# Optimization experiments

Measured on AMD Instinct MI355X. Metric: run time of the kernel, lower is better.

Reference implementation:

```python
"""One inference step of a hybrid decoder trunk (DEPTH layers) for a prompt group and a sample group sharing the same weights.

Per layer (pre-norm, plain residual adds):
  h = RMSNorm(x); u = h @ w_in  (single combined input projection, columns partitioned among head groups)
    group A (POOL_WIDTH ch, 4 channel groups): causal multi-scale mean pooling over trailing windows 2/4/8/16
        minus the token itself, per-group linear map, per-channel scale
    group B (CONV_CH ch): Conformer conv module: GLU -> causal depthwise conv (width 31) -> LayerNorm over channels
        -> swish; its final pointwise projection is the B-rows of the shared output projection
  x = x + concat(A, B) @ w_out
  x = x + CrossAttn(RMSNorm(x), memory K/V)   (4 heads, 256 memory tokens, memory RMS-normalised)
  x = x + SwiGLU(RMSNorm(x))
Final RMSNorm.

Inputs:
  x_prompt (BATCH, SEQ, D_MODEL)          positions 0..SEQ-1
  x_sample (DEC_BATCH, DEC_SEQ, D_MODEL)  positions PAST_LEN..PAST_LEN+DEC_SEQ-1
  mem_prompt (BATCH, N_MEM, D_MODEL)
  state_pool (DEPTH, DEC_BATCH, POOL_HIST, POOL_WIDTH)   last 15 pooling-input rows
  state_conv (DEPTH, DEC_BATCH, CONV_HIST, CONV_CH)      last 30 depthwise-conv-input rows
  cache_mem_k, cache_mem_v (DEPTH, DEC_BATCH, N_MEM, MEM_HEADS, MEM_HEAD_DIM)
  weights (leading DEPTH axis except g_final)
Outputs (tuple):
  y_prompt (BATCH, SEQ, D_MODEL), y_sample (DEC_BATCH, DEC_SEQ, D_MODEL),
  new_state_pool_prompt (DEPTH, BATCH, POOL_HIST, POOL_WIDTH), new_state_pool_sample (DEPTH, DEC_BATCH, POOL_HIST, POOL_WIDTH),
  new_state_conv_prompt (DEPTH, BATCH, CONV_HIST, CONV_CH), new_state_conv_sample (DEPTH, DEC_BATCH, CONV_HIST, CONV_CH),
  new_cache_mem_k_prompt, new_cache_mem_v_prompt (DEPTH, BATCH, N_MEM, MEM_HEADS, MEM_HEAD_DIM)
"""
import math
import jax, jax.numpy as jnp
from jax import lax

D_MODEL = 1024
BATCH = 8
SEQ = 2048
DEPTH = 1
DEC_BATCH = 128
DEC_SEQ = 1
PAST_LEN = 16384

MIX = D_MODEL
POOL_WIDTH = MIX // 2
POOL_WINDOWS = (2, 4, 8, 16)
POOL_GROUPS = len(POOL_WINDOWS)
POOL_GROUP_W = POOL_WIDTH // POOL_GROUPS
POOL_HIST = max(POOL_WINDOWS) - 1
CONV_CH = MIX - POOL_WIDTH
CONV_K = 31
CONV_HIST = CONV_K - 1
IN_COLS = POOL_WIDTH + 2 * CONV_CH
N_MEM = 256
MEM_HEADS = 4
MEM_HEAD_DIM = D_MODEL // MEM_HEADS
D_FF = -(-8 * D_MODEL // (3 * 256)) * 256
EPS = 1e-6


def rmsnorm(x, g):
    xf = x.astype(jnp.float32)
    y = xf * lax.rsqrt(jnp.mean(xf * xf, axis=-1, keepdims=True) + EPS)
    return (y * g.astype(jnp.float32)).astype(x.dtype)


def pool_mixer(a_ext, start_pos, w_map, b_map, scale):
    B, T, C = a_ext.shape
    L = T - POOL_HIST
    af = a_ext.astype(jnp.float32)
    csum = jnp.concatenate([jnp.zeros((B, 1, C), jnp.float32), jnp.cumsum(af, axis=1)], axis=1)
    pos = start_pos + jnp.arange(L)
    outs = []
    for g, w in enumerate(POOL_WINDOWS):
        sl = slice(g * POOL_GROUP_W, (g + 1) * POOL_GROUP_W)
        cg = csum[..., sl]
        win_sum = cg[:, POOL_HIST + 1:] - cg[:, POOL_HIST + 1 - w: POOL_HIST + 1 - w + L]
        cnt = jnp.minimum(w, pos + 1).astype(jnp.float32)[None, :, None]
        outs.append(win_sum / cnt - af[:, POOL_HIST:, sl])
    d = jnp.concatenate(outs, axis=-1).reshape(B, L, POOL_GROUPS, POOL_GROUP_W)
    y = jnp.einsum('blgc,gcd->blgd', d, w_map.astype(jnp.float32)).reshape(B, L, C)
    y = (y + b_map.astype(jnp.float32)) * scale.astype(jnp.float32)
    return y.astype(a_ext.dtype)


def conv_mixer(g_ext, w_dw, b_dw, ln_g, ln_b):
    y = lax.conv_general_dilated(g_ext, w_dw[:, None, :], window_strides=(1,), padding='VALID',
                                 dimension_numbers=('NWC', 'WIO', 'NWC'), feature_group_count=CONV_CH)
    yf = (y + b_dw).astype(jnp.float32)
    mu = jnp.mean(yf, axis=-1, keepdims=True)
    var = jnp.mean(jnp.square(yf - mu), axis=-1, keepdims=True)
    yn = (yf - mu) * lax.rsqrt(var + EPS) * ln_g.astype(jnp.float32) + ln_b.astype(jnp.float32)
    return jax.nn.silu(yn).astype(g_ext.dtype)


def mem_kv(mem, g_mem, w_k, w_v):
    B = mem.shape[0]
    m = rmsnorm(mem, g_mem)
    k = (m @ w_k).reshape(B, N_MEM, MEM_HEADS, MEM_HEAD_DIM)
    v = (m @ w_v).reshape(B, N_MEM, MEM_HEADS, MEM_HEAD_DIM)
    return k, v


def cross_attn(h, k, v, w_q, w_o):
    B, L, _ = h.shape
    q = (h @ w_q).reshape(B, L, MEM_HEADS, MEM_HEAD_DIM)
    s = jnp.einsum('blhd,bmhd->bhlm', q, k).astype(jnp.float32) / math.sqrt(MEM_HEAD_DIM)
    p = jax.nn.softmax(s, axis=-1).astype(v.dtype)
    o = jnp.einsum('bhlm,bmhd->blhd', p, v).reshape(B, L, D_MODEL)
    return o @ w_o


def layer(x, pool_hist, conv_hist, start_pos, mk, mv, g_mix, w_in, pool_map_w, pool_map_b, pool_scale,
          conv_dw_w, conv_dw_b, conv_ln_g, conv_ln_b, w_out, g_attn, w_q, w_o, g_ffn, w_gate, w_up, w_down):
    h = rmsnorm(x, g_mix)
    u = h @ w_in
    a = u[..., :POOL_WIDTH]
    val = u[..., POOL_WIDTH:POOL_WIDTH + CONV_CH]
    gate = u[..., POOL_WIDTH + CONV_CH:]
    glu = val * jax.nn.sigmoid(gate)
    a_ext = jnp.concatenate([pool_hist, a], axis=1)
    g_ext = jnp.concatenate([conv_hist, glu], axis=1)
    ya = pool_mixer(a_ext, start_pos, pool_map_w, pool_map_b, pool_scale)
    yb = conv_mixer(g_ext, conv_dw_w, conv_dw_b, conv_ln_g, conv_ln_b)
    x = x + jnp.concatenate([ya, yb], axis=-1) @ w_out
    x = x + cross_attn(rmsnorm(x, g_attn), mk, mv, w_q, w_o)
    h = rmsnorm(x, g_ffn)
    x = x + (jax.nn.silu(h @ w_gate) * (h @ w_up)) @ w_down
    return x, a_ext[:, -POOL_HIST:], g_ext[:, -CONV_HIST:]


def setup_inputs(seed: int = 0) -> dict:
    key = jax.random.key(seed)
    ks = jax.random.split(key, 32)
    f32 = jnp.float32

    def nrm(k, shape, scale=1.0):
        return jax.random.normal(k, shape, f32) * scale

    def gain(k, shape):
        return 1.0 + 0.05 * jax.random.normal(k, shape, f32)

    return {
        "x_prompt": nrm(ks[0], (BATCH, SEQ, D_MODEL)),
        "x_sample": nrm(ks[1], (DEC_BATCH, DEC_SEQ, D_MODEL)),
        "mem_prompt": nrm(ks[2], (BATCH, N_MEM, D_MODEL)),
        "state_pool": nrm(ks[3], (DEPTH, DEC_BATCH, POOL_HIST, POOL_WIDTH)),
        "state_conv": nrm(ks[4], (DEPTH, DEC_BATCH, CONV_HIST, CONV_CH), 0.5),
        "cache_mem_k": nrm(ks[5], (DEPTH, DEC_BATCH, N_MEM, MEM_HEADS, MEM_HEAD_DIM)),
        "cache_mem_v": nrm(ks[6], (DEPTH, DEC_BATCH, N_MEM, MEM_HEADS, MEM_HEAD_DIM)),
        "g_mix": gain(ks[7], (DEPTH, D_MODEL)),
        "w_in": nrm(ks[8], (DEPTH, D_MODEL, IN_COLS), D_MODEL ** -0.5),
        "pool_map_w": nrm(ks[9], (DEPTH, POOL_GROUPS, POOL_GROUP_W, POOL_GROUP_W), POOL_GROUP_W ** -0.5),
        "pool_map_b": nrm(ks[10], (DEPTH, POOL_WIDTH), 0.02),
        "pool_scale": gain(ks[11], (DEPTH, POOL_WIDTH)),
        "conv_dw_w": nrm(ks[12], (DEPTH, CONV_K, CONV_CH), CONV_K ** -0.5),
        "conv_dw_b": nrm(ks[13], (DEPTH, CONV_CH), 0.02),
        "conv_ln_g": gain(ks[14], (DEPTH, CONV_CH)),
        "conv_ln_b": nrm(ks[15], (DEPTH, CONV_CH), 0.02),
        "w_out": nrm(ks[16], (DEPTH, MIX, D_MODEL), MIX ** -0.5),
        "g_attn": gain(ks[17], (DEPTH, D_MODEL)),
        "g_mem": gain(ks[18], (DEPTH, D_MODEL)),
        "w_q": nrm(ks[19], (DEPTH, D_MODEL, D_MODEL), D_MODEL ** -0.5),
        "w_k": nrm(ks[20], (DEPTH, D_MODEL, D_MODEL), D_MODEL ** -0.5),
        "w_v": nrm(ks[21], (DEPTH, D_MODEL, D_MODEL), D_MODEL ** -0.5),
        "w_o": nrm(ks[22], (DEPTH, D_MODEL, D_MODEL), D_MODEL ** -0.5),
        "g_ffn": gain(ks[23], (DEPTH, D_MODEL)),
        "w_gate": nrm(ks[24], (DEPTH, D_MODEL, D_FF), D_MODEL ** -0.5),
        "w_up": nrm(ks[25], (DEPTH, D_MODEL, D_FF), D_MODEL ** -0.5),
        "w_down": nrm(ks[26], (DEPTH, D_FF, D_MODEL), D_FF ** -0.5),
        "g_final": gain(ks[27], (D_MODEL,)),
    }


def reference(x_prompt, x_sample, mem_prompt, state_pool, state_conv, cache_mem_k, cache_mem_v,
              g_mix, w_in, pool_map_w, pool_map_b, pool_scale, conv_dw_w, conv_dw_b, conv_ln_g, conv_ln_b,
              w_out, g_attn, g_mem, w_q, w_k, w_v, w_o, g_ffn, w_gate, w_up, w_down, g_final):
    xp, xs = x_prompt, x_sample
    pool_p, pool_s, conv_p, conv_s, mk_p, mv_p = [], [], [], [], [], []
    for l in range(DEPTH):
        shared = (g_mix[l], w_in[l], pool_map_w[l], pool_map_b[l], pool_scale[l], conv_dw_w[l], conv_dw_b[l],
                  conv_ln_g[l], conv_ln_b[l], w_out[l], g_attn[l], w_q[l], w_o[l], g_ffn[l], w_gate[l], w_up[l],
                  w_down[l])
        mk, mv = mem_kv(mem_prompt, g_mem[l], w_k[l], w_v[l])
        zp = jnp.zeros((xp.shape[0], POOL_HIST, POOL_WIDTH), xp.dtype)
        zc = jnp.zeros((xp.shape[0], CONV_HIST, CONV_CH), xp.dtype)
        xp, hp, cp = layer(xp, zp, zc, 0, mk, mv, *shared)
        xs, hs, cs = layer(xs, state_pool[l], state_conv[l], PAST_LEN, cache_mem_k[l], cache_mem_v[l], *shared)
        pool_p.append(hp); pool_s.append(hs); conv_p.append(cp); conv_s.append(cs)
        mk_p.append(mk); mv_p.append(mv)
    y_prompt = rmsnorm(xp, g_final)
    y_sample = rmsnorm(xs, g_final)
    return (y_prompt, y_sample, jnp.stack(pool_p), jnp.stack(pool_s), jnp.stack(conv_p), jnp.stack(conv_s),
            jnp.stack(mk_p), jnp.stack(mv_p))
```

## Files before the change

kernel.hip:

```cpp
#include <hip/hip_runtime.h>
#include <hip/hip_cooperative_groups.h>
#include <cstdio>
#include <cstdint>
namespace cg = cooperative_groups;
namespace pg8 {
#define PG8_LAS __attribute__((address_space(3)))
typedef unsigned short bf16_t;
typedef short bf16x8 __attribute__((ext_vector_type(8)));
typedef float f32x4 __attribute__((ext_vector_type(4)));
typedef unsigned u32x4 __attribute__((ext_vector_type(4)));
constexpr int BM = 256, BK = 64, HALF = 128, HTB = HALF * BK * 2  , STAGE_BYTES = 8 * HTB, NXCD = 8, WGM = 8;

__host__ __device__ __forceinline__ int lds_byte(int r, int c) { const int st = (r >> 4) * 2 + (c >> 5), rr = r & 15, cc = c & 31, ob = rr * 64 + cc * 2; return st * 1024 + (ob ^ (((ob >> 9) & 1) << 5)); }
__host__ __device__ __forceinline__ void stage_rc(int b, int& R, int& C) { const int st = b / 1024, sb = b % 1024, swz = sb ^ (((sb >> 9) & 1) << 5); R = (st >> 1) * 16 + swz / 64; C = (st & 1) * 32 + (swz % 64) / 2; }
__host__ __device__ __forceinline__ int perm32(int rho) { const int n = rho >> 4, i = rho & 15; return 8 * (i >> 2) + 4 * n + (i & 3); }

struct Unit { int pm, pn; };
struct Gemm { const bf16_t* A; const bf16_t* Bt; int M, N, K; };

struct StaticOrder {
    int nM, nN, nwg, G, c;
    __host__ __device__ void init(int M, int N, int G_, int c_) { nM = M / BM; nN = N / BM; nwg = nM * nN; G = G_; c = c_; }
    __host__ __device__ bool next(int i, Unit& u) const {
        const long L = (long)i * G + c; if (L >= nwg) return false;
// ... 360 lines not shown
            float v[15];
#pragma unroll
            for (int j = 0; j < 15; ++j) v[j] = spool[(size_t)(b * 15 + j) * 512 + ch];
            const int w = 2 << (ch >> 7); float sacc = 0.f;
#pragma unroll
            for (int j = 0; j < 15; ++j) { if (j >= 1) a.out[O_PS + (size_t)(b * 15 + j - 1) * 512 + ch] = v[j]; if (j >= 16 - w) sacc += v[j]; }
            HP[e] = sacc;
        }
    }
}

template <bool PAIR, class Fn>
__device__ __forceinline__ void skinny(const bf16* A, const bf16* Bt, int K, int nColBlk, int c, int G, LAS float* red, int tid, const Fn& fn) {
    const int lane = tid & 63, wave = __builtin_amdgcn_readfirstlane(tid >> 6), fr = lane & 15, fq = lane >> 4;
    const int nItems = nColBlk * 4, kw = K >> 3;
    for (int it = c; it < nItems; it += G) {
        const int rb = it & 3, cb = it >> 2;
        const int n0 = PAIR ? ((cb >> 3) * 256 + (cb & 7) * 16) : cb * 16;
        const bf16* ap = A + (size_t)(32 * rb + fr) * K + wave * kw + 8 * fq;
        const bf16* bp = Bt + (size_t)(n0 + fr) * K + wave * kw + 8 * fq;
        f32x4 c00 = {0.f, 0.f, 0.f, 0.f}, c01 = c00, c10 = c00, c11 = c00;
        for (int ks = 0; ks < kw; ks += 32) {
            const bf16x8 b0 = *(const bf16x8*)(bp + ks), a0 = *(const bf16x8*)(ap + ks), a1 = *(const bf16x8*)(ap + (size_t)16 * K + ks);
            c00 = __builtin_amdgcn_mfma_f32_16x16x32_bf16(b0, a0, c00, 0, 0, 0); c01 = __builtin_amdgcn_mfma_f32_16x16x32_bf16(b0, a1, c01, 0, 0, 0);
            if (PAIR) { const bf16x8 b1 = *(const bf16x8*)(bp + (size_t)128 * K + ks);
                c10 = __builtin_amdgcn_mfma_f32_16x16x32_bf16(b1, a0, c10, 0, 0, 0); c11 = __builtin_amdgcn_mfma_f32_16x16x32_bf16(b1, a1, c11, 0, 0, 0); }
        }
        LAS float* rw = red + wave * 1024;
        *(LAS f32x4*)(rw + fr * 16 + 4 * fq) = c00; *(LAS f32x4*)(rw + (16 + fr) * 16 + 4 * fq) = c01;
        if (PAIR) { *(LAS f32x4*)(rw + 512 + fr * 16 + 4 * fq) = c10; *(LAS f32x4*)(rw + 512 + (16 + fr) * 16 + 4 * fq) = c11; }
        __syncthreads();
        float v0 = 0.f, v1 = 0.f;
#pragma unroll
        for (int w = 0; w < 8; ++w) { v0 += red[w * 1024 + tid]; if (PAIR) v1 += red[w * 1024 + 512 + tid]; }
        fn(32 * rb + (tid >> 4), cb * 16 + (tid & 15), cb, v0, v1);
        __syncthreads();
    }
}
__device__ __forceinline__ float red16(float s) { s += __shfl_xor(s, 1); s += __shfl_xor(s, 2); s += __shfl_xor(s, 4); s += __shfl_xor(s, 8); return s; }
__device__ __forceinline__ float rstd_s(const float* p, int row, int ci) {
    const float* q = p + row * 64 + ci; return 1.0f / sqrtf(red16((q[0] + q[16]) + (q[32] + q[48])) * (1.0f / DM) + EPS);
}
struct SkRaw { float* O; int ld; __device__ __forceinline__ void operator()(int row, int col, int, float v0, float) const { O[(size_t)row * ld + col] = v0; } };
template <bool RES_BF16> struct SkRes { const void* resid; bf16* xb; float* ssq;
    __device__ __forceinline__ void operator()(int row, int col, int cb, float v0, float) const {
        const size_t off = (size_t)row * DM + col; const float r = RES_BF16 ? bf2f(((const bf16*)resid)[off]) : ((const float*)resid)[off];
        const float x = r + v0; xb[off] = (bf16)f2bf(x);
        const float ss = red16(x * x); if ((col & 15) == 0) ssq[row * 64 + cb] = ss; } };
struct SkQ { const float* ssq; bf16* Q; __device__ __forceinline__ void operator()(int row, int col, int, float v0, float) const {
        const float rs = rstd_s(ssq, row, col & 15) * QSCALE; Q[(size_t)row * DM + col] = (bf16)f2bf(v0 * rs); } };
struct SkGU { const float* ssq; bf16* F; __device__ __forceinline__ void operator()(int row, int col, int, float v0, float v1) const {
        const float rs = rstd_s(ssq, row, col & 15); const float g = v0 * rs; F[(size_t)row * FF + col] = (bf16)f2bf(g * sigm(g) * (v1 * rs)); } };

constexpr int MX_YC = 0, MX_D = 65536, MX_DSTRIDE = 1040;
template <int W> __device__ __forceinline__ void pool_half(const bf16* AP, int b, int t0, int r0, int tid, LAS unsigned char* lds) {
    float in[16 + W - 1];
#pragma unroll
    for (int i = 0; i < 16 + W - 1; ++i) { const int t = t0 + r0 - (W - 1) + i; const int tt = t < 0 ? 0 : t; const float v = bf2f(AP[(size_t)(b * SEQ + tt) * 512 + tid]); in[i] = t >= 0 ? v : 0.f; }
#pragma unroll
    for (int r = 0; r < 16; ++r) { float s = 0.f;
#pragma unroll
        for (int j = 0; j < W; ++j) s += in[r + j];
        const int t = t0 + r0 + r; const int cnt = (t + 1 < W) ? (t + 1) : W;
        const float d = s / (float)cnt - in[r + W - 1];
        *(LAS bf16*)(lds + MX_D + (r0 + r) * MX_DSTRIDE + tid * 2) = (bf16)f2bf(d); }
}
__device__ __forceinline__ void mixer_finish(const Args& a, LAS unsigned char* lds, int crow0, int tid, int lane, int wave) {
    bf16* C = (bf16*)(a.ws + WS_C);
    const LAS float* yc = (const LAS float*)(lds + MX_YC);
    { const f32x4 g0 = *(const f32x4*)(a.in[14] + lane * 8), g1 = *(const f32x4*)(a.in[14] + lane * 8 + 4), b0 = *(const f32x4*)(a.in[15] + lane * 8), b1 = *(const f32x4*)(a.in[15] + lane * 8 + 4);
#pragma unroll
      for (int i = 0; i < 4; ++i) { const int r = 4 * wave + i;
        const f32x4 y0 = *(const LAS f32x4*)(yc + r * 512 + lane * 8), y1 = *(const LAS f32x4*)(yc + r * 512 + lane * 8 + 4);
        const float mu = wave_sum((y0.x + y0.y) + (y0.z + y0.w) + (y1.x + y1.y) + (y1.z + y1.w)) * (1.0f / 512.0f);
        const f32x4 d0 = y0 - mu, d1 = y1 - mu;
        const float var = wave_sum((d0.x * d0.x + d0.y * d0.y) + (d0.z * d0.z + d0.w * d0.w) + (d1.x * d1.x + d1.y * d1.y) + (d1.z * d1.z + d1.w * d1.w)) * (1.0f / 512.0f);
        const float rs = 1.0f / sqrtf(var + EPS);
        f32x4 n0 = d0 * rs * g0 + b0, n1 = d1 * rs * g1 + b1;
#pragma unroll
        for (int j = 0; j < 4; ++j) { n0[j] = n0[j] * sigm(n0[j]); n1[j] = n1[j] * sigm(n1[j]); }
        u32x4 o; o.x = pk2(n0.x, n0.y); o.y = pk2(n0.z, n0.w); o.z = pk2(n1.x, n1.y); o.w = pk2(n1.z, n1.w);
        *(u32x4*)(C + (size_t)(crow0 + r) * DM + 512 + lane * 8) = o; } }
    { const int g = wave >> 1, nh = wave & 1, fr = lane & 15, fq = lane >> 4;
      const bf16* WT = (const bf16*)(a.ws + WS_WMAP) + (size_t)g * 16384;
      f32x4 acc[2][4];
#pragma unroll
      for (int mb = 0; mb < 2; ++mb)
#pragma unroll
          for (int nb = 0; nb < 4; ++nb) acc[mb][nb] = (f32x4){0.f, 0.f, 0.f, 0.f};
#pragma unroll
      for (int kc = 0; kc < 4; ++kc) {
          bf16x8 af[2];
#pragma unroll
          for (int mb = 0; mb < 2; ++mb) af[mb] = *(const LAS bf16x8*)(lds + MX_D + (16 * mb + fr) * MX_DSTRIDE + (g * 128 + 32 * kc + 8 * fq) * 2);
#pragma unroll
          for (int nb = 0; nb < 4; ++nb) { const bf16x8 bf = *(const bf16x8*)(WT + (size_t)(64 * nh + 16 * nb + fr) * 128 + 32 * kc + 8 * fq);
#pragma unroll
              for (int mb = 0; mb < 2; ++mb) acc[mb][nb] = __builtin_amdgcn_mfma_f32_16x16x32_bf16(bf, af[mb], acc[mb][nb], 0, 0, 0); }
      }
#pragma unroll
      for (int nb = 0; nb < 4; ++nb) { const int ch = g * 128 + 64 * nh + 16 * nb + 4 * fq;
          const f32x4 bm = *(const f32x4*)(a.in[10] + ch), sc = *(const f32x4*)(a.in[11] + ch);
#pragma unroll
          for (int mb = 0; mb < 2; ++mb) { const f32x4 y = (acc[mb][nb] + bm) * sc; u32x2 o; o.x = pk2(y.x, y.y); o.y = pk2(y.z, y.w);
              *(u32x2*)(C + (size_t)(crow0 + 16 * mb + fr) * DM + ch) = o; } } }
}
__device__ __forceinline__ void mixer_prompt_unit(const Args& a, LAS unsigned char* lds, int u, int tid, int lane, int wave) {
    const int b = u >> 6, t0 = (u & 63) * 32;
    const bf16* GLU = (const bf16*)(a.ws + WS_GLU); const bf16* AP = (const bf16*)(a.ws + WS_AP);
    LAS float* yc = (LAS float*)(lds + MX_YC);
    { float w[31];
#pragma unroll
      for (int j = 0; j < 31; ++j) w[j] = a.in[12][j * 512 + tid];
      const float bias = a.in[13][tid];
#pragma unroll 1
      for (int h = 0; h < 2; ++h) { const int r0 = 16 * h; float in[46];
#pragma unroll
          for (int i = 0; i < 46; ++i) { const int t = t0 + r0 - 30 + i; const int tt = t < 0 ? 0 : t; const float v = bf2f(GLU[(size_t)(b * SEQ + tt) * 512 + tid]); in[i] = t >= 0 ? v : 0.f; }
#pragma unroll
          for (int r = 0; r < 16; ++r) { float acc = bias;
#pragma unroll
              for (int j = 0; j < 31; ++j) acc += w[j] * in[r + j];
              yc[(r0 + r) * 512 + tid] = acc; } } }
    { const int g = tid >> 7;
#pragma unroll 1
      for (int h = 0; h < 2; ++h) {
          if (g == 0) pool_half<2>(AP, b, t0, 16 * h, tid, lds); else if (g == 1) pool_half<4>(AP, b, t0, 16 * h, tid, lds);
          else if (g == 2) pool_half<8>(AP, b, t0, 16 * h, tid, lds); else pool_half<16>(AP, b, t0, 16 * h, tid, lds); } }
    __syncthreads();
    mixer_finish(a, lds, b * SEQ + t0, tid, lane, wave);
    __syncthreads();
}
__device__ __forceinline__ void mixer_sample_unit(const Args& a, LAS unsigned char* lds, int su, int tid, int lane, int wave) {
    const float* US = (const float*)(a.ws + WS_US); const float* HC = (const float*)(a.ws + WS_HC); const float* HP = (const float*)(a.ws + WS_HP);
    LAS float* yc = (LAS float*)(lds + MX_YC);
    const float w30 = a.in[12][30 * 512 + tid]; const int wdt = 2 << (tid >> 7); const float invw = 1.0f / (float)wdt;
    const int gcol = 512 + (tid >> 7) * 256 + (tid & 127);
#pragma unroll 4
    for (int s = 0; s < 32; ++s) { const int bs = 32 * su + s;
        const float val = US[(size_t)bs * 1536 + gcol], gate = US[(size_t)bs * 1536 + gcol + 128], av = US[(size_t)bs * 1536 + tid];
        const float glu = val * sigm(gate);
        a.out[O_CS + (size_t)(bs * 30 + 29) * 512 + tid] = glu; a.out[O_PS + (size_t)(bs * 15 + 14) * 512 + tid] = av;
        yc[s * 512 + tid] = HC[bs * 512 + tid] + w30 * glu;
        const float d = (av + HP[bs * 512 + tid]) * invw - av;
        *(LAS bf16*)(lds + MX_D + s * MX_DSTRIDE + tid * 2) = (bf16)f2bf(d); }
    __syncthreads();
    mixer_finish(a, lds, MP + 32 * su, tid, lane, wave);
    __syncthreads();
}

constexpr int AT_K = 0, AT_KSTR = 528, AT_V = 64 * AT_KSTR, AT_VSTR = 144;
__device__ __forceinline__ float fexp2(float x) { return __builtin_amdgcn_exp2f(x); }
__device__ __forceinline__ void attn_prompt_unit(const Args& a, LAS unsigned char* lds, int u, int tid, int lane, int wave) {
    const int qb = u & 15, h = (u >> 4) & 3, b = u >> 6, fr = lane & 15, fq = lane >> 4;
    const bf16* Q = (const bf16*)(a.ws + WS_Q); const bf16* KB = (const bf16*)(a.ws + WS_KB); const bf16* VT = (const bf16*)(a.ws + WS_VT); bf16* O = (bf16*)(a.ws + WS_O);
    const size_t rowq = (size_t)b * SEQ + qb * 128 + wave * 16 + fr;
    bf16x8 qf[8];
#pragma unroll
    for (int kd = 0; kd < 8; ++kd) qf[kd] = *(const bf16x8*)(Q + rowq * DM + h * 256 + 32 * kd + 8 * fq);
    f32x4 o[16];
#pragma unroll
    for (int i = 0; i < 16; ++i) o[i] = (f32x4){0.f, 0.f, 0.f, 0.f};
    float mrun = -INFINITY, lrun = 0.f;
    u32x4 kr[4], vr[4];
#define AT_LOAD(c) do { _Pragma("unroll") for (int i = 0; i < 4; ++i) { const int p = tid + 512 * i; \
        kr[i] = *(const u32x4*)(KB + (size_t)(b * 256 + 64 * (c) + (p >> 5)) * DM + h * 256 + (p & 31) * 8); \
        vr[i] = *(const u32x4*)(VT + (size_t)(h * 256 + (p >> 3)) * 2048 + b * 256 + 64 * (c) + (p & 7) * 8); } } while (0)
    AT_LOAD(0);
#pragma unroll 1
    for (int c = 0; c < 4; ++c) {
        __syncthreads();
#pragma unroll
        for (int i = 0; i < 4; ++i) { const int p = tid + 512 * i;
            *(LAS u32x4*)(lds + AT_K + (p >> 5) * AT_KSTR + (p & 31) * 16) = kr[i];
            *(LAS u32x4*)(lds + AT_V + (p >> 3) * AT_VSTR + (p & 7) * 16) = vr[i]; }
        __syncthreads();
        if (c < 3) AT_LOAD(c + 1);
        f32x4 s[4];
#pragma unroll
        for (int nb = 0; nb < 4; ++nb) { s[nb] = (f32x4){0.f, 0.f, 0.f, 0.f};
#pragma unroll
            for (int kd = 0; kd < 8; ++kd) { const bf16x8 kf = *(const LAS bf16x8*)(lds + AT_K + (16 * nb + fr) * AT_KSTR + kd * 64 + fq * 16);
                s[nb] = __builtin_amdgcn_mfma_f32_16x16x32_bf16(kf, qf[kd], s[nb], 0, 0, 0); } }
        float mx = s[0][0];
#pragma unroll
        for (int nb = 0; nb < 4; ++nb)
#pragma unroll
            for (int j = 0; j < 4; ++j) mx = fmaxf(mx, s[nb][j]);
        mx = fmaxf(mx, __shfl_xor(mx, 16)); mx = fmaxf(mx, __shfl_xor(mx, 32));
        const float mnew = fmaxf(mrun, mx), alpha = fexp2(mrun - mnew);
        float ps = 0.f;
#pragma unroll
        for (int nb = 0; nb < 4; ++nb)
#pragma unroll
            for (int j = 0; j < 4; ++j) { s[nb][j] = fexp2(s[nb][j] - mnew); ps += s[nb][j]; }
        ps += __shfl_xor(ps, 16); ps += __shfl_xor(ps, 32);
        lrun = lrun * alpha + ps; mrun = mnew;
#pragma unroll
        for (int i = 0; i < 16; ++i) o[i] = o[i] * alpha;
#pragma unroll
        for (int kb = 0; kb < 2; ++kb) {
            u32x4 pw; pw.x = pg8::cvt_pk_bf16(s[2 * kb][0], s[2 * kb][1]); pw.y = pg8::cvt_pk_bf16(s[2 * kb][2], s[2 * kb][3]);
            pw.z = pg8::cvt_pk_bf16(s[2 * kb + 1][0], s[2 * kb + 1][1]); pw.w = pg8::cvt_pk_bf16(s[2 * kb + 1][2], s[2 * kb + 1][3]);
            const bf16x8 pf = __builtin_bit_cast(bf16x8, pw);
#pragma unroll
            for (int db = 0; db < 16; ++db) {
                const u32x2 v0 = *(const LAS u32x2*)(lds + AT_V + (16 * db + fr) * AT_VSTR + kb * 64 + fq * 8), v1 = *(const LAS u32x2*)(lds + AT_V + (16 * db + fr) * AT_VSTR + kb * 64 + 32 + fq * 8);
                u32x4 vw; vw.x = v0.x; vw.y = v0.y; vw.z = v1.x; vw.w = v1.y;
                o[db] = __builtin_amdgcn_mfma_f32_16x16x32_bf16(__builtin_bit_cast(bf16x8, vw), pf, o[db], 0, 0, 0); }
        }
    }
#undef AT_LOAD
    const float inv = 1.0f / lrun;
#pragma unroll
    for (int db = 0; db < 16; ++db) { const f32x4 y = o[db] * inv; u32x2 w; w.x = pg8::cvt_pk_bf16(y.x, y.y); w.y = pg8::cvt_pk_bf16(y.z, y.w);
        *(u32x2*)(O + rowq * DM + h * 256 + 16 * db + 4 * fq) = w; }
}
__device__ __forceinline__ void attn_sample_unit(const Args& a, LAS unsigned char* lds, int u, int tid, int lane, int wave) {
    const int b = u >> 2, h = u & 3;
    const bf16* Q = (const bf16*)(a.ws + WS_Q) + (size_t)(MP + b) * DM + h * 256; bf16* O = (bf16*)(a.ws + WS_O) + (size_t)(MP + b) * DM + h * 256;
    const float* ck = a.in[5] + ((size_t)b * 256 * 4 + h) * 256 + lane * 4; const float* cv = a.in[6] + ((size_t)b * 256 * 4 + h) * 256 + lane * 4;
    LAS float* sc = (LAS float*)lds; LAS float* pn = sc + 256; LAS float* red = sc + 512;
    const u32x2 qw = *(const u32x2*)(Q + lane * 4);
    const f32x4 q = {__builtin_bit_cast(float, qw.x << 16), __builtin_bit_cast(float, qw.x & 0xffff0000u), __builtin_bit_cast(float, qw.y << 16), __builtin_bit_cast(float, qw.y & 0xffff0000u)};
    float mine = 0.f;
#pragma unroll 16
    for (int i = 0; i < 32; ++i) { const f32x4 kv = *(const f32x4*)(ck + (size_t)(32 * wave + i) * 1024);
        const float sdot = wave_sum((kv.x * q.x + kv.y * q.y) + (kv.z * q.z + kv.w * q.w)); mine = (lane == i) ? sdot : mine; }
    __syncthreads();
    if (lane < 32) sc[32 * wave + lane] = mine;
    __syncthreads();
    { const f32x4 sv = *(const LAS f32x4*)(sc + lane * 4); const float mx = wave_max(fmaxf(fmaxf(sv.x, sv.y), fmaxf(sv.z, sv.w)));
      f32x4 e; e.x = fexp2(sv.x - mx); e.y = fexp2(sv.y - mx); e.z = fexp2(sv.z - mx); e.w = fexp2(sv.w - mx);
      const float inv = 1.0f / wave_sum((e.x + e.y) + (e.z + e.w));
      if (wave == 0) *(LAS f32x4*)(pn + lane * 4) = e * inv; }
    __syncthreads();
    f32x4 acc = {0.f, 0.f, 0.f, 0.f};
#pragma unroll 16
    for (int i = 0; i < 32; ++i) { const f32x4 vv = *(const f32x4*)(cv + (size_t)(32 * wave + i) * 1024); const float p = pn[32 * wave + i]; acc += vv * p; }
    *(LAS f32x4*)(red + wave * 256 + lane * 4) = acc;
    __syncthreads();
    if (tid < 256) { float s = 0.f;
#pragma unroll
        for (int w = 0; w < 8; ++w) s += red[w * 256 + tid];
        O[tid] = (bf16)f2bf(s); }
    __syncthreads();
}

#define XB_TMO      128
#define XB_XCNT(j)  (256  + 64 * (j))
#define XB_XSUB(j)  (1280 + 64 * (j))
#define XB_XGEN(j)  (2304 + 64 * (j))
#define XB_TOP      3328
#define XB_TOPGEN   3392
#define XCD_BAR_WORDS 3456
#define XB_SPIN_CAP (1u << 18)

__device__ __forceinline__ unsigned xb_ld(unsigned* p)              { return __hip_atomic_load(p, __ATOMIC_RELAXED, __HIP_MEMORY_SCOPE_AGENT); }
__device__ __forceinline__ unsigned xb_add(unsigned* p, unsigned v) { return __hip_atomic_fetch_add(p, v, __ATOMIC_RELAXED, __HIP_MEMORY_SCOPE_AGENT); }
__device__ __forceinline__ unsigned xb_xcc_id() { return (unsigned)__builtin_amdgcn_s_getreg((3 << 11) | 20) & 0xFu; }
#define XB_SPIN(cond, bar) do { unsigned _sp = 0; while (cond) { __builtin_amdgcn_s_sleep(1); \
    if ((++_sp & 255u) == 0u) { if (xb_ld(&(bar)[XB_TMO])) break; if (_sp > XB_SPIN_CAP) { atomicAdd(&(bar)[XB_TMO], 1u); break; } } } } while (0)

struct XcdBarrier {
    unsigned* bar; unsigned x;
    volatile LAS unsigned* st;
};

__device__ __forceinline__ XcdBarrier xcd_barrier_post(unsigned* bar, volatile LAS unsigned* st) {
    XcdBarrier b; b.bar = bar; b.x = xb_xcc_id(); b.st = st;
    if (threadIdx.x == 0) (void)xb_add(&bar[XB_XCNT(b.x)], 1u);
    return b;
}
__device__ __forceinline__ void xcd_barrier_complete(unsigned* bar, unsigned x, unsigned& nloc, unsigned& nx) {
    const unsigned G = gridDim.x * gridDim.y * gridDim.z;
    unsigned sum, cnt, mine, sp = 0u;
    for (;;) {
        sum = 0u; cnt = 0u; mine = 0u;
#pragma unroll
        for (unsigned j = 0; j < 16; ++j) { const unsigned c = xb_ld(&bar[XB_XCNT(j)]); sum += c; cnt += (c > 0u) ? 1u : 0u; mine = (j == x) ? c : mine; }
        if (sum == G) break;
        __builtin_amdgcn_s_sleep(1);
        if ((++sp & 255u) == 0u) { if (xb_ld(&bar[XB_TMO])) break; if (sp > XB_SPIN_CAP) { atomicAdd(&bar[XB_TMO], 1u); break; } }
    }
    nloc = mine > 0u ? mine : 1u; nx = cnt > 0u ? cnt : 1u;
}

__device__ __forceinline__ void xcd_barrier(const XcdBarrier& b) {
    asm volatile("s_waitcnt vmcnt(0)" ::: "memory");
    __syncthreads();
    if (threadIdx.x == 0) {
        unsigned* bar = b.bar;
        __builtin_amdgcn_s_waitcnt(0);
        unsigned nloc = b.st[0], nx = b.st[1];
        if (nloc == 0u) { xcd_barrier_complete(bar, b.x, nloc, nx); b.st[0] = nloc; b.st[1] = nx; }
        const unsigned old = xb_add(&bar[XB_XSUB(b.x)], 1u);
        const unsigned gen = old / nloc;
        if (old + 1u == (gen + 1u) * nloc) {
// ... 6 lines not shown
            __builtin_amdgcn_fence(__ATOMIC_ACQUIRE, "agent");
            xb_add(&bar[XB_XGEN(b.x)], 1u);
            asm volatile("s_waitcnt vmcnt(0)" ::: "memory");
        } else {
            XB_SPIN(xb_ld(&bar[XB_XGEN(b.x)]) == gen, bar);
            __builtin_amdgcn_fence(__ATOMIC_ACQUIRE, "agent");
            asm volatile("s_waitcnt vmcnt(0)" ::: "memory");
        }
    }
    __syncthreads();
}

constexpr int CW_BAR = 4096;
constexpr int MISC_OFF = 131072 + 320;
__global__ void __launch_bounds__(512, 2) fwd_kernel(Args a) {
    extern __shared__ __attribute__((aligned(16))) unsigned char lds_raw[];
    LAS unsigned char* lds = (LAS unsigned char*)lds_raw;
    const int tid = threadIdx.x, lane = tid & 63, wave = __builtin_amdgcn_readfirstlane(tid >> 6);
    const int G = gridDim.x, bid = blockIdx.x;
    unsigned char* ws = a.ws;
    const int lo = a.ph_lo, hi = a.ph_hi;
    cg::grid_group grid = cg::this_grid();
    for (int u = tid; u < (LDS_BYTES - 131072) / 4; u += 512) ((LAS unsigned*)(lds + 131072))[u] = 0u;
    __syncthreads();
    volatile LAS unsigned* MISC = (volatile LAS unsigned*)(lds + MISC_OFF);
    XcdBarrier bar; bar.bar = (unsigned*)(ws + WS_CTL) + CW_BAR; bar.x = 0; bar.st = nullptr;
    if (hi - lo > 1) bar = xcd_barrier_post((unsigned*)(ws + WS_CTL) + CW_BAR, MISC + 8);
    if (lo < 0) grid.sync();
#define IN(k) (lo <= (k) && (k) < hi)
#define SEAM(k) do { if (lo <= (k) && (k) + 1 < hi) xcd_barrier(bar); } while (0)
    bf16* HB = (bf16*)(ws + WS_HB); bf16* C = (bf16*)(ws + WS_C); bf16* X3B = (bf16*)(ws + WS_X1); bf16* X1B = (bf16*)(ws + WS_X1B); bf16* Qb = (bf16*)(ws + WS_Q);
    bf16* Ob = (bf16*)(ws + WS_O); bf16* X2B = (bf16*)(ws + WS_X2B); bf16* Fb = (bf16*)(ws + WS_F);
    float* SSQ1 = (float*)(ws + WS_SSQ1); float* SSQ2 = (float*)(ws + WS_SSQ2); float* SSQ3 = (float*)(ws + WS_SSQ3);
    float* SSQ1S = (float*)(ws + WS_SSQS); float* SSQ2S = SSQ1S + NS * 64; float* SSQ3S = SSQ2S + NS * 64;
    LAS float* red = (LAS float*)lds;

    if (IN(0)) { p0_prologue(a, lds, bid, G, tid, lane, wave); }
    SEAM(0);
    if (IN(1)) {
        { pg8::Gemm g{HB, (const bf16*)(ws + WS_WIN), MP, 1536, 1024}; pg8::StaticOrder S; S.init(MP, 1536, G, bid);
          pg8::EpiIn E{(bf16*)(ws + WS_AP), (bf16*)(ws + WS_GLU), a.out + O_PP, a.out + O_CP};
          pg8::gemm_phase<pg8::EpiIn, pg8::StaticOrder, true, true>(lds, g, S, E); }
        { pg8::Gemm g{(const bf16*)(ws + WS_MB), (const bf16*)(ws + WS_WKV), MMEM, 2048, 1024}; pg8::StaticOrder S; S.init(MMEM, 2048, G, (bid + G - (128 % G)) % G);
          pg8::EpiKV E{a.out + O_MK, a.out + O_MV, (bf16*)(ws + WS_KB)};
          pg8::gemm_phase<pg8::EpiKV, pg8::StaticOrder, true, true>(lds, g, S, E); }
        { pg8::Gemm g{(const bf16*)(ws + WS_WKV) + (size_t)1024 * 1024, (const bf16*)(ws + WS_MB), 1024, MMEM, 1024}; pg8::StaticOrder S; S.init(1024, MMEM, G, (bid + G - (192 % G)) % G);
          pg8::EpiPlain E{(bf16*)(ws + WS_VT), 2048};
          pg8::gemm_phase<pg8::EpiPlain, pg8::StaticOrder, true, true>(lds, g, S, E); }
        __syncthreads();
        { SkRaw f{(float*)(ws + WS_US), 1536}; const int ge = G > 32 ? 32 : G, cc = (bid + G - (224 % G)) % G; if (cc < ge) skinny<false>(HB + (size_t)MP * DM, (const bf16*)(ws + WS_WIN), 1024, 96, cc, ge, red, tid, f); }
    }
    SEAM(1);
    if (IN(2)) {
        for (int u = bid; u < 512 + 4; u += G) { if (u < 512) mixer_prompt_unit(a, lds, u, tid, lane, wave); else mixer_sample_unit(a, lds, u - 512, tid, lane, wave); }
    }
    SEAM(2);
    if (IN(3)) {
        { pg8::Gemm g{C, (const bf16*)(ws + WS_WOUT), MP, 1024, 1024}; pg8::StaticOrder S; S.init(MP, 1024, G, bid);
          pg8::EpiRes<false> E{a.in[0], X1B, SSQ1};
          pg8::gemm_phase<pg8::EpiRes<false>, pg8::StaticOrder, false, true>(lds, g, S, E); }
        __syncthreads();
        { SkRes<false> f{a.in[1], X1B + (size_t)MP * DM, SSQ1S}; skinny<false>(C + (size_t)MP * DM, (const bf16*)(ws + WS_WOUT), 1024, 64, bid, G, red, tid, f); }
    }
    SEAM(3);
    if (IN(4)) {
        { pg8::Gemm g{X1B, (const bf16*)(ws + WS_WQ), MP, 1024, 1024}; pg8::StaticOrder S; S.init(MP, 1024, G, bid);
          pg8::EpiQ E{SSQ1, Qb, QSCALE};
          pg8::gemm_phase<pg8::EpiQ, pg8::StaticOrder, false, true>(lds, g, S, E); }
        __syncthreads();
        { SkQ f{SSQ1S, Qb + (size_t)MP * DM}; skinny<false>(X1B + (size_t)MP * DM, (const bf16*)(ws + WS_WQ), 1024, 64, bid, G, red, tid, f); }
    }
    SEAM(4);
    if (IN(5)) {
        for (int u = bid; u < 512; u += G) attn_prompt_unit(a, lds, u, tid, lane, wave);
        __syncthreads();
        for (int u = bid; u < 512; u += G) attn_sample_unit(a, lds, u, tid, lane, wave);
    }
    SEAM(5);
    if (IN(6)) {
        { pg8::Gemm g{Ob, (const bf16*)(ws + WS_WO), MP, 1024, 1024}; pg8::StaticOrder S; S.init(MP, 1024, G, bid);
          pg8::EpiRes<true> E{X1B, X2B, SSQ2};
          pg8::gemm_phase<pg8::EpiRes<true>, pg8::StaticOrder, false, true>(lds, g, S, E); }
        __syncthreads();
        { SkRes<true> f{X1B + (size_t)MP * DM, X2B + (size_t)MP * DM, SSQ2S}; skinny<false>(Ob + (size_t)MP * DM, (const bf16*)(ws + WS_WO), 1024, 64, bid, G, red, tid, f); }
    }
    SEAM(6);
    if (IN(7)) {
        { pg8::Gemm g{X2B, (const bf16*)(ws + WS_WGU), MP, FF2, 1024}; pg8::StaticOrder S; S.init(MP, FF2, G, bid);
          pg8::EpiGU E{SSQ2, Fb};
          pg8::gemm_phase<pg8::EpiGU, pg8::StaticOrder, true, true>(lds, g, S, E); }
        __syncthreads();
        { SkGU f{SSQ2S, Fb + (size_t)MP * FF}; const int half = G >= 2 ? G / 2 : 1;
          if (bid >= G - half) skinny<true>(X2B + (size_t)MP * DM, (const bf16*)(ws + WS_WGU), 1024, 176, bid - (G - half), half, red, tid, f); }
    }
    SEAM(7);
    if (IN(8)) {
        { pg8::Gemm g{Fb, (const bf16*)(ws + WS_WD), MP, 1024, FF}; pg8::StaticOrder S; S.init(MP, 1024, G, bid);
          pg8::EpiRes<true> E{X2B, X3B, SSQ3};
          pg8::gemm_phase<pg8::EpiRes<true>, pg8::StaticOrder, false, true>(lds, g, S, E); }
        __syncthreads();
        { SkRes<true> f{X2B + (size_t)MP * DM, X3B + (size_t)MP * DM, SSQ3S}; skinny<false>(Fb + (size_t)MP * FF, (const bf16*)(ws + WS_WD), FF, 64, bid, G, red, tid, f); }
    }
    SEAM(8);
    if (IN(9)) {
        const int gw = bid * 8 + wave, NGW = G * 8;
        const f32x4* gf = (const f32x4*)a.in[27] + lane;
        for (int m = gw; m < MALL; m += NGW) {
            float* yrow; float ssum;
            if (m < MP) { yrow = a.out + O_Y + (size_t)m * DM; const float v = (lane < 16) ? SSQ3[(size_t)m * 16 + lane] : 0.f; ssum = wave_sum(v); }
            else { yrow = a.out + O_YS + (size_t)(m - MP) * DM; ssum = wave_sum(SSQ3S[(m - MP) * 64 + lane]); }
            const float rstd = 1.0f / sqrtf(ssum * (1.0f / DM) + EPS);
            const u32x2* xr = (const u32x2*)(X3B + (size_t)m * DM) + lane; f32x4* yr = (f32x4*)yrow + lane;
#pragma unroll
            for (int j = 0; j < 4; ++j) { const u32x2 w = xr[64 * j];
                const f32x4 v = {__builtin_bit_cast(float, w.x << 16), __builtin_bit_cast(float, w.x & 0xffff0000u), __builtin_bit_cast(float, w.y << 16), __builtin_bit_cast(float, w.y & 0xffff0000u)};
                yr[64 * j] = v * rstd * gf[64 * j]; }
        }
    }
#undef IN
#undef SEAM
}

#ifndef MK_MULTI
#define MK_MULTI 0
#endif
extern "C" void kernel_launch(void* const* d_in, const int* in_sizes, int n_in, void* d_out, int out_size, void* d_ws, size_t ws_size, hipStream_t stream) {
    static int grid = 0;
    if (grid == 0) {
        if (n_in != 28 || ws_size < WS_END) { fprintf(stderr, "kernel_launch: unexpected n_in %d / ws_size %zu\n", n_in, ws_size); grid = -1; return; }
// ... 22 lines not shown
```

Before: 808.3 us.

## Pipeline mixer tile loads through LDS and split sample cross-attention across memory quarters

The mixer phase now works on 16-row units (1024 units instead of 512). Each unit's GLU and pooling input rows are staged into LDS with vectorized loads, and the next unit's global loads are prefetched into registers while the current unit computes. This replaces the scalar per-thread global reads. Sample cross-attention now has each wave handle a quarter of the memory tokens for one of two (batch, head) pairs, using double-buffered nontemporal K/V loads and a split-softmax merge in LDS. The aim is to hide global latency and raise parallelism, at the cost of more registers and more barriers.

After: 794.3 us. No clear change (-1.7%).

```diff
diff --git a/kernel.hip b/kernel.hip
--- a/kernel.hip
+++ b/kernel.hip
@@ -436,25 +436,26 @@
 struct SkGU { const float* ssq; bf16* F; __device__ __forceinline__ void operator()(int row, int col, int, float v0, float v1) const {
         const float rs = rstd_s(ssq, row, col & 15); const float g = v0 * rs; F[(size_t)row * FF + col] = (bf16)f2bf(g * sigm(g) * (v1 * rs)); } };
 
-constexpr int MX_YC = 0, MX_D = 65536, MX_DSTRIDE = 1040;
-template <int W> __device__ __forceinline__ void pool_half(const bf16* AP, int b, int t0, int r0, int tid, LAS unsigned char* lds) {
+constexpr int MX_TG = 0, MX_TA = 46 * 1024, MX_YC = MX_TA + 31 * 1024, MX_D = MX_YC + 16 * 2048, MX_DSTRIDE = 1040, MX_NPIECE = (46 + 31) * 64;
+static_assert(MX_D + 16 * MX_DSTRIDE <= 131072, "mixer LDS");
+template <int W> __device__ __forceinline__ void pool16(int t0, int tid, LAS unsigned char* lds) {
     float in[16 + W - 1];
 #pragma unroll
-    for (int i = 0; i < 16 + W - 1; ++i) { const int t = t0 + r0 - (W - 1) + i; const int tt = t < 0 ? 0 : t; const float v = bf2f(AP[(size_t)(b * SEQ + tt) * 512 + tid]); in[i] = t >= 0 ? v : 0.f; }
+    for (int i = 0; i < 16 + W - 1; ++i) in[i] = bf2f(*(const LAS bf16*)(lds + MX_TA + (16 - W + i) * 1024 + tid * 2));
 #pragma unroll
     for (int r = 0; r < 16; ++r) { float s = 0.f;
 #pragma unroll
         for (int j = 0; j < W; ++j) s += in[r + j];
-        const int t = t0 + r0 + r; const int cnt = (t + 1 < W) ? (t + 1) : W;
+        const int t = t0 + r; const int cnt = (t + 1 < W) ? (t + 1) : W;
         const float d = s / (float)cnt - in[r + W - 1];
-        *(LAS bf16*)(lds + MX_D + (r0 + r) * MX_DSTRIDE + tid * 2) = (bf16)f2bf(d); }
+        *(LAS bf16*)(lds + MX_D + r * MX_DSTRIDE + tid * 2) = (bf16)f2bf(d); }
 }
 __device__ __forceinline__ void mixer_finish(const Args& a, LAS unsigned char* lds, int crow0, int tid, int lane, int wave) {
     bf16* C = (bf16*)(a.ws + WS_C);
     const LAS float* yc = (const LAS float*)(lds + MX_YC);
     { const f32x4 g0 = *(const f32x4*)(a.in[14] + lane * 8), g1 = *(const f32x4*)(a.in[14] + lane * 8 + 4), b0 = *(const f32x4*)(a.in[15] + lane * 8), b1 = *(const f32x4*)(a.in[15] + lane * 8 + 4);
 #pragma unroll
-      for (int i = 0; i < 4; ++i) { const int r = 4 * wave + i;
+      for (int i = 0; i < 2; ++i) { const int r = 2 * wave + i;
         const f32x4 y0 = *(const LAS f32x4*)(yc + r * 512 + lane * 8), y1 = *(const LAS f32x4*)(yc + r * 512 + lane * 8 + 4);
         const float mu = wave_sum((y0.x + y0.y) + (y0.z + y0.w) + (y1.x + y1.y) + (y1.z + y1.w)) * (1.0f / 512.0f);
         const f32x4 d0 = y0 - mu, d1 = y1 - mu;
@@ -467,69 +468,74 @@
         *(u32x4*)(C + (size_t)(crow0 + r) * DM + 512 + lane * 8) = o; } }
     { const int g = wave >> 1, nh = wave & 1, fr = lane & 15, fq = lane >> 4;
       const bf16* WT = (const bf16*)(a.ws + WS_WMAP) + (size_t)g * 16384;
-      f32x4 acc[2][4];
-#pragma unroll
-      for (int mb = 0; mb < 2; ++mb)
-#pragma unroll
-          for (int nb = 0; nb < 4; ++nb) acc[mb][nb] = (f32x4){0.f, 0.f, 0.f, 0.f};
+      f32x4 acc[4];
+#pragma unroll
+      for (int nb = 0; nb < 4; ++nb) acc[nb] = (f32x4){0.f, 0.f, 0.f, 0.f};
 #pragma unroll
       for (int kc = 0; kc < 4; ++kc) {
-          bf16x8 af[2];
-#pragma unroll
-          for (int mb = 0; mb < 2; ++mb) af[mb] = *(const LAS bf16x8*)(lds + MX_D + (16 * mb + fr) * MX_DSTRIDE + (g * 128 + 32 * kc + 8 * fq) * 2);
+          const bf16x8 af = *(const LAS bf16x8*)(lds + MX_D + fr * MX_DSTRIDE + (g * 128 + 32 * kc + 8 * fq) * 2);
 #pragma unroll
           for (int nb = 0; nb < 4; ++nb) { const bf16x8 bf = *(const bf16x8*)(WT + (size_t)(64 * nh + 16 * nb + fr) * 128 + 32 * kc + 8 * fq);
-#pragma unroll
-              for (int mb = 0; mb < 2; ++mb) acc[mb][nb] = __builtin_amdgcn_mfma_f32_16x16x32_bf16(bf, af[mb], acc[mb][nb], 0, 0, 0); }
+              acc[nb] = __builtin_amdgcn_mfma_f32_16x16x32_bf16(bf, af, acc[nb], 0, 0, 0); }
       }
 #pragma unroll
       for (int nb = 0; nb < 4; ++nb) { const int ch = g * 128 + 64 * nh + 16 * nb + 4 * fq;
           const f32x4 bm = *(const f32x4*)(a.in[10] + ch), sc = *(const f32x4*)(a.in[11] + ch);
-#pragma unroll
-          for (int mb = 0; mb < 2; ++mb) { const f32x4 y = (acc[mb][nb] + bm) * sc; u32x2 o; o.x = pk2(y.x, y.y); o.y = pk2(y.z, y.w);
-              *(u32x2*)(C + (size_t)(crow0 + 16 * mb + fr) * DM + ch) = o; } } }
-}
-__device__ __forceinline__ void mixer_prompt_unit(const Args& a, LAS unsigned char* lds, int u, int tid, int lane, int wave) {
-    const int b = u >> 6, t0 = (u & 63) * 32;
+          const f32x4 y = (acc[nb] + bm) * sc; u32x2 o; o.x = pk2(y.x, y.y); o.y = pk2(y.z, y.w);
+          *(u32x2*)(C + (size_t)(crow0 + fr) * DM + ch) = o; } }
+}
+__device__ __forceinline__ void mixer_phase(const Args& a, LAS unsigned char* lds, int bid, int G, int tid, int lane, int wave) {
     const bf16* GLU = (const bf16*)(a.ws + WS_GLU); const bf16* AP = (const bf16*)(a.ws + WS_AP);
     LAS float* yc = (LAS float*)(lds + MX_YC);
-    { float w[31];
-#pragma unroll
-      for (int j = 0; j < 31; ++j) w[j] = a.in[12][j * 512 + tid];
-      const float bias = a.in[13][tid];
-#pragma unroll 1
-      for (int h = 0; h < 2; ++h) { const int r0 = 16 * h; float in[46];
-#pragma unroll
-          for (int i = 0; i < 46; ++i) { const int t = t0 + r0 - 30 + i; const int tt = t < 0 ? 0 : t; const float v = bf2f(GLU[(size_t)(b * SEQ + tt) * 512 + tid]); in[i] = t >= 0 ? v : 0.f; }
+    u32x4 pr[10];
+#define MX_LOAD(u) do { const int b_ = (u) >> 7, t0_ = ((u) & 127) * 16; _Pragma("unroll") for (int i = 0; i < 10; ++i) { const int p = tid + 512 * i; \
+        if (p < MX_NPIECE) { const bool isg = p < 46 * 64; const int q = isg ? p : p - 46 * 64; const int t = t0_ - (isg ? 30 : 15) + (q >> 6); const int tt = t < 0 ? 0 : t; \
+            const u32x4 v = *(const u32x4*)((isg ? GLU : AP) + (size_t)(b_ * SEQ + tt) * 512 + (q & 63) * 8); pr[i] = t >= 0 ? v : (u32x4){0u, 0u, 0u, 0u}; } } } while (0)
+    int u = bid; bool have = u < 1024;
+    if (have) MX_LOAD(u);
+    float w[31];
+#pragma unroll
+    for (int j = 0; j < 31; ++j) w[j] = a.in[12][j * 512 + tid];
+    const float bias = a.in[13][tid];
+    while (have) {
+        __syncthreads();
+#pragma unroll
+        for (int i = 0; i < 10; ++i) { const int p = tid + 512 * i; if (p < MX_NPIECE) *(LAS u32x4*)(lds + p * 16) = pr[i]; }
+        __syncthreads();
+        const int b = u >> 7, t0 = (u & 127) * 16;
+        const int un = u + G; const bool hn = un < 1024;
+        if (hn) MX_LOAD(un);
+        { float in[46];
+#pragma unroll
+          for (int i = 0; i < 46; ++i) in[i] = bf2f(*(const LAS bf16*)(lds + MX_TG + i * 1024 + tid * 2));
 #pragma unroll
           for (int r = 0; r < 16; ++r) { float acc = bias;
 #pragma unroll
               for (int j = 0; j < 31; ++j) acc += w[j] * in[r + j];
-              yc[(r0 + r) * 512 + tid] = acc; } } }
-    { const int g = tid >> 7;
-#pragma unroll 1
-      for (int h = 0; h < 2; ++h) {
-          if (g == 0) pool_half<2>(AP, b, t0, 16 * h, tid, lds); else if (g == 1) pool_half<4>(AP, b, t0, 16 * h, tid, lds);
-          else if (g == 2) pool_half<8>(AP, b, t0, 16 * h, tid, lds); else pool_half<16>(AP, b, t0, 16 * h, tid, lds); } }
-    __syncthreads();
-    mixer_finish(a, lds, b * SEQ + t0, tid, lane, wave);
-    __syncthreads();
-}
-__device__ __forceinline__ void mixer_sample_unit(const Args& a, LAS unsigned char* lds, int su, int tid, int lane, int wave) {
+              yc[r * 512 + tid] = acc; } }
+        { const int g = tid >> 7;
+          if (g == 0) pool16<2>(t0, tid, lds); else if (g == 1) pool16<4>(t0, tid, lds); else if (g == 2) pool16<8>(t0, tid, lds); else pool16<16>(t0, tid, lds); }
+        __syncthreads();
+        mixer_finish(a, lds, b * SEQ + t0, tid, lane, wave);
+        u = un; have = hn;
+    }
+#undef MX_LOAD
     const float* US = (const float*)(a.ws + WS_US); const float* HC = (const float*)(a.ws + WS_HC); const float* HP = (const float*)(a.ws + WS_HP);
-    LAS float* yc = (LAS float*)(lds + MX_YC);
-    const float w30 = a.in[12][30 * 512 + tid]; const int wdt = 2 << (tid >> 7); const float invw = 1.0f / (float)wdt;
-    const int gcol = 512 + (tid >> 7) * 256 + (tid & 127);
-#pragma unroll 4
-    for (int s = 0; s < 32; ++s) { const int bs = 32 * su + s;
-        const float val = US[(size_t)bs * 1536 + gcol], gate = US[(size_t)bs * 1536 + gcol + 128], av = US[(size_t)bs * 1536 + tid];
-        const float glu = val * sigm(gate);
-        a.out[O_CS + (size_t)(bs * 30 + 29) * 512 + tid] = glu; a.out[O_PS + (size_t)(bs * 15 + 14) * 512 + tid] = av;
-        yc[s * 512 + tid] = HC[bs * 512 + tid] + w30 * glu;
-        const float d = (av + HP[bs * 512 + tid]) * invw - av;
-        *(LAS bf16*)(lds + MX_D + s * MX_DSTRIDE + tid * 2) = (bf16)f2bf(d); }
-    __syncthreads();
-    mixer_finish(a, lds, MP + 32 * su, tid, lane, wave);
+    for (int su = (bid + 8) % G; su < 8; su += G) {
+        __syncthreads();
+        const float w30 = w[30]; const int wdt = 2 << (tid >> 7); const float invw = 1.0f / (float)wdt;
+        const int gcol = 512 + (tid >> 7) * 256 + (tid & 127);
+#pragma unroll
+        for (int s2 = 0; s2 < 16; ++s2) { const int bs = 16 * su + s2;
+            const float val = US[(size_t)bs * 1536 + gcol], gate = US[(size_t)bs * 1536 + gcol + 128], av = US[(size_t)bs * 1536 + tid];
+            const float glu = val * sigm(gate);
+            a.out[O_CS + (size_t)(bs * 30 + 29) * 512 + tid] = glu; a.out[O_PS + (size_t)(bs * 15 + 14) * 512 + tid] = av;
+            yc[s2 * 512 + tid] = HC[bs * 512 + tid] + w30 * glu;
+            const float d = (av + HP[bs * 512 + tid]) * invw - av;
+            *(LAS bf16*)(lds + MX_D + s2 * MX_DSTRIDE + tid * 2) = (bf16)f2bf(d); }
+        __syncthreads();
+        mixer_finish(a, lds, MP + 16 * su, tid, lane, wave);
+    }
     __syncthreads();
 }
 
@@ -600,34 +606,44 @@
     for (int db = 0; db < 16; ++db) { const f32x4 y = o[db] * inv; u32x2 w; w.x = pg8::cvt_pk_bf16(y.x, y.y); w.y = pg8::cvt_pk_bf16(y.z, y.w);
         *(u32x2*)(O + rowq * DM + h * 256 + 16 * db + 4 * fq) = w; }
 }
-__device__ __forceinline__ void attn_sample_unit(const Args& a, LAS unsigned char* lds, int u, int tid, int lane, int wave) {
-    const int b = u >> 2, h = u & 3;
-    const bf16* Q = (const bf16*)(a.ws + WS_Q) + (size_t)(MP + b) * DM + h * 256; bf16* O = (bf16*)(a.ws + WS_O) + (size_t)(MP + b) * DM + h * 256;
-    const float* ck = a.in[5] + ((size_t)b * 256 * 4 + h) * 256 + lane * 4; const float* cv = a.in[6] + ((size_t)b * 256 * 4 + h) * 256 + lane * 4;
-    LAS float* sc = (LAS float*)lds; LAS float* pn = sc + 256; LAS float* red = sc + 512;
+__device__ __forceinline__ float rdlane(float v, int l) { return __builtin_bit_cast(float, __builtin_amdgcn_readlane(__builtin_bit_cast(int, v), l)); }
+__device__ __forceinline__ void attn_sample_item(const Args& a, LAS unsigned char* lds, int item, int tid, int lane, int wave) {
+    const int u = 2 * item + (wave >> 2), qt = wave & 3, b = u >> 2, h = u & 3;
+    const bf16* Q = (const bf16*)(a.ws + WS_Q) + (size_t)(MP + b) * DM + h * 256;
+    const float* ck = a.in[5] + ((size_t)(b * 256 + 64 * qt) * 4 + h) * 256 + lane * 4; const float* cv = a.in[6] + ((size_t)(b * 256 + 64 * qt) * 4 + h) * 256 + lane * 4;
     const u32x2 qw = *(const u32x2*)(Q + lane * 4);
     const f32x4 q = {__builtin_bit_cast(float, qw.x << 16), __builtin_bit_cast(float, qw.x & 0xffff0000u), __builtin_bit_cast(float, qw.y << 16), __builtin_bit_cast(float, qw.y & 0xffff0000u)};
+    f32x4 A[8], B[8];
+#define SA_PTR(j) (((j) < 8 ? ck : cv) + (size_t)(((j) & 7) * 8) * 1024)
+#define SA_LOAD(buf, j) do { const float* bp_ = SA_PTR(j); _Pragma("unroll") for (int i = 0; i < 8; ++i) buf[i] = __builtin_nontemporal_load((const f32x4*)(bp_ + (size_t)i * 1024)); } while (0)
+#define SA_DOTS(buf, j) do { _Pragma("unroll") for (int i = 0; i < 8; ++i) { const float sd = wave_sum((buf[i].x * q.x + buf[i].y * q.y) + (buf[i].z * q.z + buf[i].w * q.w)); mine = (lane == 8 * (j) + i) ? sd : mine; } } while (0)
+#define SA_ACC(buf, j) do { _Pragma("unroll") for (int i = 0; i < 8; ++i) { const float pi = pl[8 * (j) + i]; acc += buf[i] * pi; } } while (0)
     float mine = 0.f;
-#pragma unroll 16
-    for (int i = 0; i < 32; ++i) { const f32x4 kv = *(const f32x4*)(ck + (size_t)(32 * wave + i) * 1024);
-        const float sdot = wave_sum((kv.x * q.x + kv.y * q.y) + (kv.z * q.z + kv.w * q.w)); mine = (lane == i) ? sdot : mine; }
+    SA_LOAD(A, 0); SA_LOAD(B, 1);
+#pragma unroll 1
+    for (int j = 0; j < 8; j += 2) { SA_DOTS(A, j); SA_LOAD(A, j + 2); SA_DOTS(B, j + 1); SA_LOAD(B, j + 3); }
+    const float mloc = wave_max(mine); const float p = fexp2(mine - mloc); const float lloc = wave_sum(p);
+    LAS float* pl = (LAS float*)(lds + 16384) + wave * 64;
+    pl[lane] = p; LDS_WAIT();
+    f32x4 acc = {0.f, 0.f, 0.f, 0.f};
+#pragma unroll 1
+    for (int j = 0; j < 8; j += 2) { SA_ACC(A, j); if (j + 2 < 8) SA_LOAD(A, j + 10); SA_ACC(B, j + 1); if (j + 2 < 8) SA_LOAD(B, j + 11); }
+#undef SA_PTR
+#undef SA_LOAD
+#undef SA_DOTS
+#undef SA_ACC
+    LAS float* po = (LAS float*)lds; LAS float* ml = po + 8 * 256;
     __syncthreads();
-    if (lane < 32) sc[32 * wave + lane] = mine;
+    *(LAS f32x4*)(po + wave * 256 + lane * 4) = acc; if (lane == 0) { ml[2 * wave] = mloc; ml[2 * wave + 1] = lloc; }
     __syncthreads();
-    { const f32x4 sv = *(const LAS f32x4*)(sc + lane * 4); const float mx = wave_max(fmaxf(fmaxf(sv.x, sv.y), fmaxf(sv.z, sv.w)));
-      f32x4 e; e.x = fexp2(sv.x - mx); e.y = fexp2(sv.y - mx); e.z = fexp2(sv.z - mx); e.w = fexp2(sv.w - mx);
-      const float inv = 1.0f / wave_sum((e.x + e.y) + (e.z + e.w));
-      if (wave == 0) *(LAS f32x4*)(pn + lane * 4) = e * inv; }
-    __syncthreads();
-    f32x4 acc = {0.f, 0.f, 0.f, 0.f};
-#pragma unroll 16
-    for (int i = 0; i < 32; ++i) { const f32x4 vv = *(const f32x4*)(cv + (size_t)(32 * wave + i) * 1024); const float p = pn[32 * wave + i]; acc += vv * p; }
-    *(LAS f32x4*)(red + wave * 256 + lane * 4) = acc;
-    __syncthreads();
-    if (tid < 256) { float s = 0.f;
-#pragma unroll
-        for (int w = 0; w < 8; ++w) s += red[w * 256 + tid];
-        O[tid] = (bf16)f2bf(s); }
+    { const int ul = tid >> 8, d = tid & 255;
+      const float m0 = ml[8 * ul], m1 = ml[8 * ul + 2], m2 = ml[8 * ul + 4], m3 = ml[8 * ul + 6];
+      const float M = fmaxf(fmaxf(m0, m1), fmaxf(m2, m3));
+      const float e0 = fexp2(m0 - M), e1 = fexp2(m1 - M), e2 = fexp2(m2 - M), e3 = fexp2(m3 - M);
+      const float den = (e0 * ml[8 * ul + 1] + e1 * ml[8 * ul + 3]) + (e2 * ml[8 * ul + 5] + e3 * ml[8 * ul + 7]);
+      const float num = (e0 * po[(4 * ul) * 256 + d] + e1 * po[(4 * ul + 1) * 256 + d]) + (e2 * po[(4 * ul + 2) * 256 + d] + e3 * po[(4 * ul + 3) * 256 + d]);
+      const int uu = 2 * item + ul;
+      ((bf16*)(a.ws + WS_O))[(size_t)(MP + (uu >> 2)) * DM + (uu & 3) * 256 + d] = (bf16)f2bf(num / den); }
     __syncthreads();
 }
 
@@ -740,7 +756,7 @@
     }
     SEAM(1);
     if (IN(2)) {
-        for (int u = bid; u < 512 + 4; u += G) { if (u < 512) mixer_prompt_unit(a, lds, u, tid, lane, wave); else mixer_sample_unit(a, lds, u - 512, tid, lane, wave); }
+        mixer_phase(a, lds, bid, G, tid, lane, wave);
     }
     SEAM(2);
     if (IN(3)) {
@@ -762,7 +778,7 @@
     if (IN(5)) {
         for (int u = bid; u < 512; u += G) attn_prompt_unit(a, lds, u, tid, lane, wave);
         __syncthreads();
-        for (int u = bid; u < 512; u += G) attn_sample_unit(a, lds, u, tid, lane, wave);
+        for (int it = bid; it < 256; it += G) attn_sample_item(a, lds, it, tid, lane, wave);
     }
     SEAM(5);
     if (IN(6)) {
```
